# Optimization experiments

Hardware: AMD Instinct MI355X
Metric: run time of the kernel (lower is better)

Reference implementation:

```python
"""One inference step of a hybrid decoder layer stack (DEPTH layers), run on a prompt group and a sample group that share the same weights.

Per layer: xn = RMSNorm(x). A single combined input projection W_in maps xn to
[B | C | h | q | k | v | gate_conv | gate_attn].
Branch A (short gated conv): u = C*h, y_A = W_conv_out(B * dwconv3(u)), causal depthwise width-3 conv.
Branch B (sliding-window GQA, window 128): 16 query heads and 4 kv heads. Logits get a T5 relative-position
bias (32 log buckets per head, one table shared by all layers) and a learned per-head sink in the softmax
denominator, computed in banded 128-query blocks. y_B = W_attn_out(attn).
Merge: m = sigmoid(gate_conv)*y_A + sigmoid(gate_attn)*y_B, then x = x + W_o(m).
Then x = x + SwiGLU(RMSNorm(x)). Output = final RMSNorm.

Inputs:
  x_prompt   (BATCH, SEQ, D_MODEL)           positions 0..SEQ-1
  x_sample   (DEC_BATCH, DEC_SEQ, D_MODEL)   positions PAST_LEN..PAST_LEN+DEC_SEQ-1
  cache_k    (DEPTH, DEC_BATCH, min(WINDOW,PAST_LEN), N_KV_HEADS, HEAD_DIM)  last window keys
  cache_v    (DEPTH, DEC_BATCH, min(WINDOW,PAST_LEN), N_KV_HEADS, HEAD_DIM)  last window values
  state_conv (DEPTH, DEC_BATCH, CONV_WIDTH-1, D_CONV)  last pre-conv rows u = C*h
  weights (see setup_inputs)
Returns (y_prompt, y_sample, new_k_prompt, new_v_prompt, new_conv_prompt, new_k_sample, new_v_sample, new_conv_sample):
  y_prompt        (BATCH, SEQ, D_MODEL)
  y_sample        (DEC_BATCH, DEC_SEQ, D_MODEL)
  new_k_prompt    (DEPTH, BATCH, min(WINDOW,SEQ), N_KV_HEADS, HEAD_DIM)
  new_v_prompt    (DEPTH, BATCH, min(WINDOW,SEQ), N_KV_HEADS, HEAD_DIM)
  new_conv_prompt (DEPTH, BATCH, CONV_WIDTH-1, D_CONV)
  new_k_sample    (DEPTH, DEC_BATCH, min(WINDOW,PAST_LEN), N_KV_HEADS, HEAD_DIM)  updated window buffer
  new_v_sample    (DEPTH, DEC_BATCH, min(WINDOW,PAST_LEN), N_KV_HEADS, HEAD_DIM)
  new_conv_sample (DEPTH, DEC_BATCH, CONV_WIDTH-1, D_CONV)
"""
import math
import jax, jax.numpy as jnp
from jax import lax

D_MODEL = 2048
BATCH = 4
SEQ = 2048
DEPTH = 1
DEC_BATCH = 128
DEC_SEQ = 8
PAST_LEN = 8192

D_CONV = D_MODEL // 2
CONV_WIDTH = 3
HEAD_DIM = 64
N_HEADS = (D_MODEL // 2) // HEAD_DIM
N_KV_HEADS = N_HEADS // 4
GROUP = N_HEADS // N_KV_HEADS
D_ATTN = N_HEADS * HEAD_DIM
D_KV = N_KV_HEADS * HEAD_DIM
WINDOW = 128
NUM_BUCKETS = 32
MAX_DISTANCE = 128
D_FF = -(-8 * D_MODEL // (3 * 256)) * 256
EPS = 1e-6
SPLIT_SIZES = (D_CONV, D_CONV, D_CONV, D_ATTN, D_KV, D_KV, D_MODEL, D_MODEL)
D_IN_PROJ = 3 * D_CONV + D_ATTN + 2 * D_KV + 2 * D_MODEL


def rms_norm(x, g):
    xf = x.astype(jnp.float32)
    y = xf * lax.rsqrt(jnp.mean(xf * xf, axis=-1, keepdims=True) + EPS)
    return (y * g.astype(jnp.float32)).astype(x.dtype)


def t5_bucket(dist):
    dist = jnp.maximum(dist, 0)
    max_exact = NUM_BUCKETS // 2
    ratio = jnp.log(jnp.maximum(dist, 1).astype(jnp.float32) / max_exact) / math.log(MAX_DISTANCE / max_exact)
    large = max_exact + (ratio * (NUM_BUCKETS - max_exact)).astype(jnp.int32)
    large = jnp.minimum(large, NUM_BUCKETS - 1)
    return jnp.where(dist < max_exact, dist, large)


def window_attend(q, k, v, dist, valid, rel_bias, sinks):
    s = jnp.einsum('...qhgd,...shd->...hgqs', q, k).astype(jnp.float32) * (HEAD_DIM ** -0.5)
    bias = rel_bias.astype(jnp.float32)[t5_bucket(dist)]
    bias = jnp.moveaxis(bias, -1, 0).reshape(N_KV_HEADS, GROUP, dist.shape[0], dist.shape[1])
    s = jnp.where(valid, s + bias, -jnp.inf)
    sink = sinks.astype(jnp.float32).reshape(N_KV_HEADS, GROUP, 1, 1)
    m = jnp.maximum(jnp.max(s, axis=-1, keepdims=True), sink)
    p = jnp.exp(s - m)
    p = p / (jnp.sum(p, axis=-1, keepdims=True) + jnp.exp(sink - m))
    return jnp.einsum('...hgqs,...shd->...qhgd', p.astype(v.dtype), v)


def prompt_attention(q, k, v, rel_bias, sinks):
    b, t = q.shape[0], q.shape[1]
    nb = t // WINDOW
    qb = q.reshape(b, nb, WINDOW, N_KV_HEADS, GROUP, HEAD_DIM)
    kc = k.reshape(b, nb, WINDOW, N_KV_HEADS, HEAD_DIM)
    vc = v.reshape(b, nb, WINDOW, N_KV_HEADS, HEAD_DIM)
    kb = jnp.concatenate([jnp.concatenate([jnp.zeros_like(kc[:, :1]), kc[:, :-1]], axis=1), kc], axis=2)
    vb = jnp.concatenate([jnp.concatenate([jnp.zeros_like(vc[:, :1]), vc[:, :-1]], axis=1), vc], axis=2)
    qi = jnp.arange(WINDOW)[:, None]
    kj = jnp.arange(2 * WINDOW)[None, :]
    dist = qi + WINDOW - kj
    in_win = (dist >= 0) & (dist < WINDOW)
    key_pos = jnp.arange(nb)[:, None, None] * WINDOW - WINDOW + kj[None]
    valid = (in_win[None] & (key_pos >= 0))[:, None, None]
    o = window_attend(qb, kb, vb, dist, valid, rel_bias, sinks)
    return o.reshape(b, t, D_ATTN)


def sample_attention(q, k, v, k_win, v_win, rel_bias, sinks):
    b, t = q.shape[0], q.shape[1]
    wc = k_win.shape[1]
    kf = jnp.concatenate([k_win.astype(k.dtype), k], axis=1)
    vf = jnp.concatenate([v_win.astype(v.dtype), v], axis=1)
    dist = jnp.arange(t)[:, None] + wc - jnp.arange(wc + t)[None, :]
    valid = (dist >= 0) & (dist < WINDOW)
    o = window_attend(q.reshape(b, t, N_KV_HEADS, GROUP, HEAD_DIM), kf, vf, dist, valid, rel_bias, sinks)
    return o.reshape(b, t, D_ATTN), kf[:, -wc:], vf[:, -wc:]


def short_conv(u, prev, w):
    t = u.shape[1]
    full = jnp.concatenate([prev.astype(u.dtype), u], axis=1)
    out = w[0] * full[:, 0:t]
    for j in range(1, CONV_WIDTH):
        out = out + w[j] * full[:, j:j + t]
    return out, full[:, -(CONV_WIDTH - 1):]


def decoder_layer(x, conv_prev, k_win, v_win, rel_bias, w_in, w_conv, w_conv_out, sinks,
                  w_attn_out, w_o, g_mix, g_ffn, w_gate, w_up, w_down):
    b, t = x.shape[0], x.shape[1]
    xn = rms_norm(x, g_mix)
    z = xn @ w_in
    parts = []
    start = 0
    for size in SPLIT_SIZES:
        parts.append(z[..., start:start + size])
        start += size
    b_gate, c_gate, h_conv, q, k, v, gate_c, gate_a = parts
    u = c_gate * h_conv
    if conv_prev is None:
        conv_prev = jnp.zeros((b, CONV_WIDTH - 1, D_CONV), x.dtype)
    conv_out, conv_state = short_conv(u, conv_prev, w_conv)
    y_conv = (b_gate * conv_out) @ w_conv_out
    k = k.reshape(b, t, N_KV_HEADS, HEAD_DIM)
    v = v.reshape(b, t, N_KV_HEADS, HEAD_DIM)
    if k_win is None:
        attn = prompt_attention(q, k, v, rel_bias, sinks)
        wc = min(WINDOW, t)
        k_state, v_state = k[:, t - wc:], v[:, t - wc:]
    else:
        attn, k_state, v_state = sample_attention(q, k, v, k_win, v_win, rel_bias, sinks)
    y_attn = attn @ w_attn_out
    merged = jax.nn.sigmoid(gate_c) * y_conv + jax.nn.sigmoid(gate_a) * y_attn
    h = x + merged @ w_o
    hn = rms_norm(h, g_ffn)
    h = h + (jax.nn.silu(hn @ w_gate) * (hn @ w_up)) @ w_down
    return h, conv_state, k_state, v_state


def setup_inputs(seed: int = 0) -> dict:
    key = jax.random.key(seed)
    ks = jax.random.split(key, 20)
    f32 = jnp.float32
    wc = min(WINDOW, PAST_LEN)

    def nrm(k, shape, scale):
        return jax.random.normal(k, shape, f32) * scale

    return {
        'x_prompt': nrm(ks[0], (BATCH, SEQ, D_MODEL), 1.0),
        'x_sample': nrm(ks[1], (DEC_BATCH, DEC_SEQ, D_MODEL), 1.0),
        'cache_k': nrm(ks[2], (DEPTH, DEC_BATCH, wc, N_KV_HEADS, HEAD_DIM), 1.0),
        'cache_v': nrm(ks[3], (DEPTH, DEC_BATCH, wc, N_KV_HEADS, HEAD_DIM), 1.0),
        'state_conv': nrm(ks[4], (DEPTH, DEC_BATCH, CONV_WIDTH - 1, D_CONV), 1.0),
        'rel_bias': nrm(ks[5], (NUM_BUCKETS, N_HEADS), 0.5),
        'w_in': nrm(ks[6], (DEPTH, D_MODEL, D_IN_PROJ), D_MODEL ** -0.5),
        'w_conv': nrm(ks[7], (DEPTH, CONV_WIDTH, D_CONV), CONV_WIDTH ** -0.5),
        'w_conv_out': nrm(ks[8], (DEPTH, D_CONV, D_MODEL), D_CONV ** -0.5),
        'sinks': nrm(ks[9], (DEPTH, N_HEADS), 0.5),
        'w_attn_out': nrm(ks[10], (DEPTH, D_ATTN, D_MODEL), D_ATTN ** -0.5),
        'w_o': nrm(ks[11], (DEPTH, D_MODEL, D_MODEL), D_MODEL ** -0.5),
        'g_mix': 1.0 + nrm(ks[12], (DEPTH, D_MODEL), 0.02),
        'g_ffn': 1.0 + nrm(ks[13], (DEPTH, D_MODEL), 0.02),
        'w_gate': nrm(ks[14], (DEPTH, D_MODEL, D_FF), D_MODEL ** -0.5),
        'w_up': nrm(ks[15], (DEPTH, D_MODEL, D_FF), D_MODEL ** -0.5),
        'w_down': nrm(ks[16], (DEPTH, D_FF, D_MODEL), D_FF ** -0.5),
        'g_final': 1.0 + nrm(ks[17], (D_MODEL,), 0.02),
    }


def reference(x_prompt, x_sample, cache_k, cache_v, state_conv, rel_bias, w_in, w_conv, w_conv_out,
              sinks, w_attn_out, w_o, g_mix, g_ffn, w_gate, w_up, w_down, g_final):
    hp, hs = x_prompt, x_sample
    kp_l, vp_l, cp_l, ks_l, vs_l, cs_l = [], [], [], [], [], []
    for l in range(DEPTH):
        lw = (w_in[l], w_conv[l], w_conv_out[l], sinks[l], w_attn_out[l], w_o[l],
              g_mix[l], g_ffn[l], w_gate[l], w_up[l], w_down[l])
        hp, cp, kp, vp = decoder_layer(hp, None, None, None, rel_bias, *lw)
        hs, cs, ksm, vsm = decoder_layer(hs, state_conv[l], cache_k[l], cache_v[l], rel_bias, *lw)
        kp_l.append(kp); vp_l.append(vp); cp_l.append(cp)
        ks_l.append(ksm); vs_l.append(vsm); cs_l.append(cs)
    y_prompt = rms_norm(hp, g_final)
    y_sample = rms_norm(hs, g_final)
    return (y_prompt, y_sample, jnp.stack(kp_l), jnp.stack(vp_l), jnp.stack(cp_l),
            jnp.stack(ks_l), jnp.stack(vs_l), jnp.stack(cs_l))
```

## Files before the change

kernel.hip:

```cpp
#include <hip/hip_runtime.h>
#include <cstdio>
#include <cstdint>

#ifndef MK_N_LAUNCHES
#define MK_N_LAUNCHES 1
#endif

#define LAS __attribute__((address_space(3)))
#define GAS __attribute__((address_space(1)))
typedef unsigned short bf16_t;
typedef short bf16x8 __attribute__((ext_vector_type(8)));
typedef float f32x4 __attribute__((ext_vector_type(4)));
typedef unsigned u32x4 __attribute__((ext_vector_type(4)));
typedef unsigned u32x2 __attribute__((ext_vector_type(2)));

constexpr int D = 2048, DC = 1024, DA = 1024, DKV = 256, NIN = 8704, FF = 5632, NGU = 2 * FF;
constexpr int MP = 8192, MS = 1024, M = MP + MS;
constexpr int SEQ = 2048, NBATCH = 4, DBATCH = 128, DSEQ = 8, WIN = 128;
constexpr float EPS = 1e-6f;
constexpr size_t OUT_Y = 0, OUT_KP = (size_t)M * D, OUT_VP = OUT_KP + 131072, OUT_CP = OUT_VP + 131072, OUT_KS = OUT_CP + 8192,
                 OUT_VS = OUT_KS + 4194304, OUT_CS = OUT_VS + 4194304, OUT_END = OUT_CS + 262144;
constexpr size_t MiB = 1u << 20;
constexpr size_t WS_CTL = 0, CTL_ZERO_BYTES = 1 * MiB;
constexpr size_t WS_WIN = 1 * MiB, WS_WC = 35 * MiB, WS_WA = 39 * MiB, WS_WO = 43 * MiB, WS_WGU = 51 * MiB, WS_WD = 95 * MiB;
constexpr size_t WS_XN = 117 * MiB, WS_ACONV = WS_XN, WS_ATT = WS_XN + 18 * MiB;
constexpr size_t WS_BG = 153 * MiB, WS_U = 171 * MiB, WS_Q = 189 * MiB, WS_K = 207 * MiB, WS_V = WS_K + (size_t)M * DKV * 2;
constexpr size_t WS_SG1 = 216 * MiB, WS_SG2 = 252 * MiB;
constexpr size_t WS_ACT1 = WS_BG;
constexpr size_t WS_ACT2 = 288 * MiB;
constexpr size_t WS_END = 288 * MiB + (size_t)14 * 256 * FF * 2;
static_assert(WS_V + (size_t)M * DKV * 2 == 216 * MiB && WS_ACT1 + (size_t)22 * 256 * FF * 2 <= 216 * MiB, "ws map");
constexpr int CW_BAR = 4096;
constexpr int CW_ROWSS = 32768;
constexpr int CW_CNT = 16384;
constexpr int CW_TMO = 8;

constexpr int RING_BYTES = 131072;
constexpr int LDSCTL_OFF = RING_BYTES, MISC_OFF = LDSCTL_OFF + 320;
constexpr int LDS_BYTES = 147456;
constexpr int NWAVES = 8;

#define LDS_WAIT() asm volatile("s_waitcnt lgkmcnt(0)" ::: "memory")
#define VM_WAIT() asm volatile("s_waitcnt vmcnt(0)" ::: "memory")
typedef float f32x2_t __attribute__((ext_vector_type(2))); typedef __bf16 bf16x2_t __attribute__((ext_vector_type(2)));
__device__ __forceinline__ unsigned cvt_pk_bf16(float lo, float hi) { const f32x2_t v = {lo, hi}; const bf16x2_t b = __builtin_convertvector(v, bf16x2_t); return __builtin_bit_cast(unsigned, b); }
__device__ __forceinline__ float bf_lo(unsigned w) { return __builtin_bit_cast(float, w << 16); }
__device__ __forceinline__ float bf_hi(unsigned w) { return __builtin_bit_cast(float, w & 0xffff0000u); }
__device__ __forceinline__ float fsigmoid(float x) { return __builtin_amdgcn_rcpf(1.0f + __expf(-x)); }
__device__ __forceinline__ float wave_sum(float v) {
#pragma unroll
    for (int o = 1; o < 64; o <<= 1) v += __shfl_xor(v, o);
    return v;
}

namespace pg8 {
constexpr int BM = 256, BK = 64, HALF = 128, HTB = HALF * BK * 2, STAGE_BYTES = 8 * HTB, NXCD = 8, WGM = 8;
__host__ __device__ __forceinline__ int lds_byte(int r, int c) { const int st = (r >> 4) * 2 + (c >> 5), rr = r & 15, cc = c & 31, ob = rr * 64 + cc * 2; return st * 1024 + (ob ^ (((ob >> 9) & 1) << 5)); }
__host__ __device__ __forceinline__ void stage_rc(int b, int& R, int& C) { const int st = b / 1024, sb = b % 1024, swz = sb ^ (((sb >> 9) & 1) << 5); R = (st >> 1) * 16 + swz / 64; C = (st & 1) * 32 + (swz % 64) / 2; }
__host__ __device__ __forceinline__ int perm32(int rho) { const int n = rho >> 4, i = rho & 15; return 8 * (i >> 2) + 4 * n + (i & 3); }

struct Unit { int pm, pn, aux; };
struct OrderMap {
    int nM, nN, nwg, G, c;
    __device__ __forceinline__ void init(int nM_, int nN_, int G_, int c_) { nM = nM_; nN = nN_; nwg = nM * nN; G = G_; c = c_; }
    __device__ __forceinline__ bool tile(int i, int& pm, int& pn) const {
        const long L = (long)i * G + c; if (L >= nwg) return false;
        int wgid = (int)L; { const int q = nwg / NXCD, r = nwg % NXCD, xcd = wgid % NXCD, off = wgid / NXCD; wgid = (xcd < r ? xcd * (q + 1) : r * (q + 1) + (xcd - r) * q) + off; }
// ... 134 lines not shown
        else if (pn == 17) { dst = Vb; ld = DKV; col0 = 0; side = 2; }
        else if (pn < 26) { dst = SG1; ld = D; col0 = 256 * (pn - 18); sig = true; }
        else { dst = SG2; ld = D; col0 = 256 * (pn - 26); sig = true; }
#pragma unroll
        for (int ai = 0; ai < 2; ++ai)
#pragma unroll
            for (int m = 0; m < 4; ++m) {
                const int row = row0 + ai * HALF + m * 16;
                bool st = false; size_t sidx = 0;
                if (side) {
                    if (row < MP) { const int t = row & (SEQ - 1); st = t >= SEQ - WIN; sidx = (side == 1 ? OUT_KP : OUT_VP) + (size_t)((row >> 11) * WIN + (t - (SEQ - WIN))) * DKV; }
                    else { const int s = row - MP; st = true; sidx = (side == 1 ? OUT_KS : OUT_VS) + (size_t)((s >> 3) * WIN + (WIN - DSEQ) + (s & 7)) * DKV; }
                }
#pragma unroll
                for (int bj = 0; bj < 2; ++bj) {
                    f32x4 v0 = acc[ai][bj][m][0], v1 = acc[ai][bj][m][1];
                    if (st) { *(f32x4*)(out + sidx + bj * HALF + cl) = v0; *(f32x4*)(out + sidx + bj * HALF + cl + 4) = v1; }
                    if (sig) {
#pragma unroll
                        for (int j = 0; j < 4; ++j) { v0[j] = fsigmoid(v0[j]); v1[j] = fsigmoid(v1[j]); }
                    } else { v0 = v0 * sc; v1 = v1 * sc; }
                    *(u32x4*)(dst + (size_t)row * ld + col0 + bj * HALF + cl) = pack8(v0, v1);
                }
            }
    }
};
enum { K_MIX0 = 0, K_MIX1 = 1, K_WO = 2, K_GU = 3, K_DN0 = 4, K_DN1 = 5 };
struct SU { int kind, pm, pn; };
struct SParams { const char* a; const char* b; int nt; unsigned pitch2; unsigned* dep; unsigned need; unsigned* pub; };
struct StreamCtx {
    const char *ACONV, *ATT, *WC, *WA, *MERGED, *WO, *HB, *WGU, *ACT1, *ACT2, *WD; unsigned* cnt;
};
constexpr int ACT_SPLIT_PM = 22;
constexpr int CNT_MIX = 0, CNT_WO = 1, CNT_GU = 2;
struct StreamSched {
    int x, r; StreamCtx c;
    __device__ __forceinline__ static void tile8(int x, int t, int& pm, int& pn) {
        if (t < 32) { pm = x + 8 * (t & 3); pn = t >> 2; } else { const int s = 4 * x + (t - 32); pm = 32 + (s >> 3); pn = s & 7; } }
    __device__ __forceinline__ bool next(int k, SU& u) const {
        const int nmix = (r < 4) ? 2 : 1;
        int e, aux = 0;
        if (k < 2 * nmix) { e = r + 32 * (k >> 1); aux = k & 1; } else e = r + 32 * (k - nmix);
        if (e >= 342) return false;
        if (e < 36) { u.kind = aux ? K_MIX1 : K_MIX0; tile8(x, e, u.pm, u.pn); }
        else if (e < 72) { u.kind = K_WO; tile8(x, e - 36, u.pm, u.pn); }
        else if (e < 270) { const int q = e - 72; u.kind = K_GU;
            if (q < 160) { const int w = q & 31; u.pm = x + 8 * (w & 3); u.pn = 8 * (q >> 5) + (w >> 2); }
            else if (q < 176) { const int w = q - 160; u.pm = x + 8 * (w & 3); u.pn = 40 + (w >> 2); }
            else { const int sidx = 22 * x + (q - 176); u.pm = 32 + sidx / 44; u.pn = sidx % 44; } }
        else { const int q = e - 270; u.kind = (q & 1) ? K_DN1 : K_DN0; tile8(x, q >> 1, u.pm, u.pn); }
        return true;
    }
    __device__ __forceinline__ void params(const SU& u, SParams& p) const {
        p.dep = nullptr; p.need = 0; p.pub = nullptr;
        switch (u.kind) {
        case K_MIX0: p.a = c.ACONV + (size_t)u.pm * (256 * DC * 2); p.b = c.WC + (size_t)u.pn * (256 * DC * 2); p.nt = DC / 64; p.pitch2 = DC * 2; break;
        case K_MIX1: p.a = c.ATT + (size_t)u.pm * (256 * DA * 2); p.b = c.WA + (size_t)u.pn * (256 * DA * 2); p.nt = DA / 64; p.pitch2 = DA * 2; p.pub = c.cnt + (CNT_MIX * 36 + u.pm) * 64; break;
        case K_WO: p.a = c.MERGED + (size_t)u.pm * (256 * D * 2); p.b = c.WO + (size_t)u.pn * (256 * D * 2); p.nt = D / 64; p.pitch2 = D * 2;
            p.dep = c.cnt + (CNT_MIX * 36 + u.pm) * 64; p.need = 64; p.pub = c.cnt + (CNT_WO * 36 + u.pm) * 64; break;
        case K_GU: p.a = c.HB + (size_t)u.pm * (256 * D * 2); p.b = c.WGU + (size_t)u.pn * (256 * D * 2); p.nt = D / 64; p.pitch2 = D * 2;
            p.dep = c.cnt + (CNT_WO * 36 + u.pm) * 64; p.need = 64; p.pub = c.cnt + (CNT_GU * 36 + u.pm) * 64; break;
        default: { const int h = (u.kind == K_DN1);
            p.a = (u.pm < ACT_SPLIT_PM ? c.ACT1 + (size_t)u.pm * (256 * FF * 2) : c.ACT2 + (size_t)(u.pm - ACT_SPLIT_PM) * (256 * FF * 2)) + h * (FF);
            p.b = c.WD + (size_t)u.pn * (256 * FF * 2) + h * (FF); p.nt = FF / 128; p.pitch2 = FF * 2;
            p.dep = c.cnt + (CNT_GU * 36 + u.pm) * 64; p.need = 352; } break;
        }
    }
};
__device__ __forceinline__ bool stream_poll_once(unsigned* dep, unsigned need) {
    const bool ok = (unsigned)__builtin_amdgcn_readfirstlane(__hip_atomic_load(dep, __ATOMIC_RELAXED, __HIP_MEMORY_SCOPE_AGENT)) >= need;
    if (ok) { __builtin_amdgcn_fence(__ATOMIC_ACQUIRE, "agent"); asm volatile("s_waitcnt vmcnt(0)" ::: "memory"); }
    return ok;
}
__device__ __forceinline__ void stream_poll_block(unsigned* dep, unsigned need, unsigned* tmo) {
    unsigned spins = 0;
    while ((unsigned)__builtin_amdgcn_readfirstlane(__hip_atomic_load(dep, __ATOMIC_RELAXED, __HIP_MEMORY_SCOPE_AGENT)) < need) {
        __builtin_amdgcn_s_sleep(2);
        if ((++spins & 1023u) == 0u) { if (__hip_atomic_load(tmo, __ATOMIC_RELAXED, __HIP_MEMORY_SCOPE_AGENT) != 0u) break; if (spins > (1u << 21)) { __hip_atomic_store(tmo, 1u, __ATOMIC_RELAXED, __HIP_MEMORY_SCOPE_AGENT); break; } }
    }
    __builtin_amdgcn_fence(__ATOMIC_ACQUIRE, "agent"); asm volatile("s_waitcnt vmcnt(0)" ::: "memory");
}
__device__ __forceinline__ __amdgpu_buffer_rsrc_t mk_rsrc(const void* p) { return __builtin_amdgcn_make_buffer_rsrc(const_cast<void*>(p), 0, 0x7fffffff, 0x00020000); }
__device__ __forceinline__ void st16_wt(__amdgpu_buffer_rsrc_t rs, unsigned off, u32x4 v) { __builtin_amdgcn_raw_buffer_store_b128(v, rs, off, 0, 16); }

struct EpiStream {
    bf16_t *SG1, *SG2;
    const float *xp, *xs; float* H; float* rowss; bf16_t *ACT1, *ACT2;
    __device__ __forceinline__ bool keep(const SU& u) const { return u.kind == K_MIX0; }
    __device__ __forceinline__ void operator()(f32x4 (&acc)[2][2][4][2], const SU& u, int wr, int wc, int fr, int fq) const {
        const int row0 = u.pm * BM + wr * 64 + fr, cl = wc * 32 + 8 * fq;
        if (u.kind == K_MIX0) {
            const size_t o0 = (size_t)row0 * D + u.pn * BM + cl; const bf16_t* g2 = SG2 + o0; const bf16_t* g1 = SG1 + o0;
#pragma unroll
            for (int s = 0; s < 8; ++s) { const int ai = s >> 2, m = s & 3; const size_t off = (size_t)(ai * HALF + m * 16) * D;
#pragma unroll
                for (int bj = 0; bj < 2; ++bj) {
                    f32x4 a0, a1, c0, c1; unpack8(*(const u32x4*)(g2 + off + bj * HALF), a0, a1); unpack8(*(const u32x4*)(g1 + off + bj * HALF), c0, c1);
#pragma unroll
// ... 23 lines not shown
            WO_LD(0, 0);
#pragma unroll
            for (int s = 0; s < 8; ++s) { const int ai = s >> 2, m = s & 3; const unsigned off = (unsigned)(ai * HALF + m * 16) * D;
                if (s + 1 < 8) WO_LD(s + 1, (s + 1) & 1);
                const f32x4 h00 = xv[s & 1][0] + acc[ai][0][m][0], h01 = xv[s & 1][1] + acc[ai][0][m][1], h10 = xv[s & 1][2] + acc[ai][1][m][0], h11 = xv[s & 1][3] + acc[ai][1][m][1];
                st16_wt(rb, obf + off * 2u, pack8(h00, h01)); st16_wt(rb, obf + (off + HALF) * 2u, pack8(h10, h11));
                float ss = (h00[0] * h00[0] + h00[1] * h00[1]) + (h00[2] * h00[2] + h00[3] * h00[3]) + (h01[0] * h01[0] + h01[1] * h01[1]) + (h01[2] * h01[2] + h01[3] * h01[3])
                         + (h10[0] * h10[0] + h10[1] * h10[1]) + (h10[2] * h10[2] + h10[3] * h10[3]) + (h11[0] * h11[0] + h11[1] * h11[1]) + (h11[2] * h11[2] + h11[3] * h11[3]);
                ss += __shfl_xor(ss, 16); ss += __shfl_xor(ss, 32);
                if (fq == 0) __hip_atomic_fetch_add(rsum + ai * HALF + m * 16, ss, __ATOMIC_RELAXED, __HIP_MEMORY_SCOPE_AGENT);
            }
#undef WO_LD
        } else if (u.kind == K_GU) {
            const int ch = 128 * u.pn + cl;
            float rstd[8];
#pragma unroll
            for (int s = 0; s < 8; ++s) rstd[s] = __hip_atomic_load(rowss + row0 + (s >> 2) * HALF + (s & 3) * 16, __ATOMIC_RELAXED, __HIP_MEMORY_SCOPE_AGENT);
#pragma unroll
            for (int s = 0; s < 8; ++s) rstd[s] = __builtin_amdgcn_rsqf(rstd[s] * (1.0f / D) + EPS);
            const bool lo = u.pm < ACT_SPLIT_PM;
            const __amdgpu_buffer_rsrc_t ra = mk_rsrc(lo ? ACT1 : ACT2);
            const unsigned oa = (unsigned)(((size_t)(row0 - (lo ? 0 : ACT_SPLIT_PM * BM)) * FF + ch) * 2);
#pragma unroll
            for (int s = 0; s < 8; ++s) { const int ai = s >> 2, m = s & 3; const float rr = rstd[s];
                f32x4 o[2];
#pragma unroll
                for (int n = 0; n < 2; ++n)
#pragma unroll
                    for (int j = 0; j < 4; ++j) { const float g = acc[ai][0][m][n][j] * rr, up = acc[ai][1][m][n][j] * rr; o[n][j] = g * fsigmoid(g) * up; }
                st16_wt(ra, oa + (unsigned)(ai * HALF + m * 16) * (FF * 2), pack8(o[0], o[1]));
            }
        } else if (u.kind == K_DN0) {
            const size_t o0 = (size_t)row0 * D + u.pn * BM + cl;
            const bf16_t* hb = SG2 + o0; float* hp = H + o0;
            u32x4 hv[2][2];
            hv[0][0] = *(const u32x4*)(hb); hv[0][1] = *(const u32x4*)(hb + HALF);
#pragma unroll
            for (int s = 0; s < 8; ++s) { const int ai = s >> 2, m = s & 3; const size_t off = (size_t)(ai * HALF + m * 16) * D;
                if (s + 1 < 8) { const size_t off2 = (size_t)(((s + 1) >> 2) * HALF + ((s + 1) & 3) * 16) * D;
                    hv[(s + 1) & 1][0] = *(const u32x4*)(hb + off2); hv[(s + 1) & 1][1] = *(const u32x4*)(hb + off2 + HALF); }
#pragma unroll
                for (int bj = 0; bj < 2; ++bj) { f32x4 a0, a1; unpack8(hv[s & 1][bj], a0, a1);
                    *(f32x4*)(hp + off + bj * HALF) = a0 + acc[ai][bj][m][0]; *(f32x4*)(hp + off + bj * HALF + 4) = a1 + acc[ai][bj][m][1]; }
            }
        } else {
            bf16_t* pb = SG1 + (size_t)row0 * D + u.pn * BM + cl;
#pragma unroll
            for (int s = 0; s < 8; ++s) { const int ai = s >> 2, m = s & 3; const size_t off = (size_t)(ai * HALF + m * 16) * D;
#pragma unroll
                for (int bj = 0; bj < 2; ++bj) *(u32x4*)(pb + off + bj * HALF) = pack8(acc[ai][bj][m][0], acc[ai][bj][m][1]); }
        }
    }
};

template <class Epi, class Sched>
__device__ __forceinline__ void gemm_stream(LAS unsigned char* lds, volatile LAS unsigned* flagw, const Sched& S, const Epi& E, unsigned* tmo) {
    const int tid = threadIdx.x, wid = __builtin_amdgcn_readfirstlane(tid >> 6), lane = tid & 63, wr = wid >> 2, wc = wid & 3, fr = lane & 15, fq = lane >> 4;
    int R0, C0; stage_rc(tid * 16, R0, C0); const int Rb0 = (R0 & ~31) + perm32(R0 & 31);
    const size_t kstep = (size_t)(BK * 2);
    const unsigned ldsw = (unsigned)wid * 1024u;
    const int aoff = lds_byte(wr * 64 + fr, fq * 8), boff = lds_byte(wc * 32 + fr, fq * 8);
#define PG8_SA(b, h) (((b) * 2 + (h)) * HTB)
#define PG8_SB(b, h) ((4 + (b) * 2 + (h)) * HTB)
#define PG8_STAGE(bufoff, gbase, voff, rstep) do { \
        __builtin_amdgcn_global_load_lds((const unsigned*)((const char*)(gbase) + (voff)), (LAS unsigned*)(lds + (bufoff) + ldsw), 16, 0, 0); \
        __builtin_amdgcn_global_load_lds((const unsigned*)((const char*)(gbase) + (rstep) + (voff)), (LAS unsigned*)(lds + (bufoff) + ldsw + 8192), 16, 0, 0); } while (0)
#define PG8_LDA(dst, b, h) do { _Pragma("unroll") for (int m = 0; m < 4; ++m) _Pragma("unroll") for (int k = 0; k < 2; ++k) dst[m][k] = *(const LAS bf16x8*)(lds + PG8_SA(b, h) + aoff + m * 2048 + k * 1024); } while (0)
#define PG8_LDB(dst, b, h) do { _Pragma("unroll") for (int n = 0; n < 2; ++n) _Pragma("unroll") for (int k = 0; k < 2; ++k) dst[n][k] = *(const LAS bf16x8*)(lds + PG8_SB(b, h) + boff + n * 2048 + k * 1024); } while (0)
#define PG8_MMA(ai, bj, At, Bt) do { __builtin_amdgcn_s_setprio(1); _Pragma("unroll") for (int m = 0; m < 4; ++m) _Pragma("unroll") for (int n = 0; n < 2; ++n) _Pragma("unroll") for (int k = 0; k < 2; ++k) \
        acc[ai][bj][m][n] = __builtin_amdgcn_mfma_f32_16x16x32_bf16(Bt[n][k], At[m][k], acc[ai][bj][m][n], 0, 0, 0); __builtin_amdgcn_s_setprio(0); } while (0)
#define PG8_WAIT_V(n) asm volatile("s_waitcnt vmcnt(" #n ")" ::: "memory")
#define PG8_WAIT_L(n) asm volatile("s_waitcnt lgkmcnt(" #n ")" ::: "memory")
#define PG8_BAR __builtin_amdgcn_s_barrier()
#define PG8_SCHED __builtin_amdgcn_sched_barrier(0)
#define PG8_ZERO_ACC() do { _Pragma("unroll") for (int a = 0; a < 2; ++a) _Pragma("unroll") for (int b = 0; b < 2; ++b) _Pragma("unroll") for (int m = 0; m < 4; ++m) _Pragma("unroll") for (int n = 0; n < 2; ++n) acc[a][b][m][n] = (f32x4){0.f, 0.f, 0.f, 0.f}; } while (0)
    SU cur, nxt; SParams pc, pq; int ui = 0;
    if (!S.next(0, cur)) return;
    S.params(cur, pc);
    f32x4 acc[2][2][4][2];
    PG8_ZERO_ACC();
    bf16x8 At[4][2], B0[2][2], B1[2][2];
    unsigned known0 = 0u, known1 = 0u, known2 = 0u, known3 = 0u;
#define PG8_KNOWN(idx) ((((idx) < 32 ? known0 : (idx) < 64 ? known1 : (idx) < 96 ? known2 : known3) >> ((idx) & 31)) & 1u)
// ... 151 lines not shown
static __device__ const unsigned char T5_BUCKET[128] = {
    0, 1, 2, 3, 4, 5, 6, 7, 8, 9, 10, 11, 12, 13, 14, 15, 16, 16, 16, 17, 17, 18, 18, 18, 19, 19, 19, 20, 20, 20, 20, 21, 21, 21, 21, 22, 22, 22, 22, 22, 23, 23, 23, 23, 23, 23,
    24, 24, 24, 24, 24, 24, 25, 25, 25, 25, 25, 25, 25, 26, 26, 26, 26, 26, 26, 26, 26, 27, 27, 27, 27, 27, 27, 27, 27, 27, 27, 28, 28, 28, 28, 28, 28, 28, 28, 28, 28,
    29, 29, 29, 29, 29, 29, 29, 29, 29, 29, 29, 29, 30, 30, 30, 30, 30, 30, 30, 30, 30, 30, 30, 30, 30, 30, 31, 31, 31, 31, 31, 31, 31, 31, 31, 31, 31, 31, 31, 31, 31};

constexpr int P0_PITCH = 520;
struct P0Item { const float* W; bf16_t* WT; const float* gk; int K, N, k0, n0, dr; };
__device__ __forceinline__ bool p0_decode(const Args& a, unsigned char* ws, int it, P0Item& q) {
    constexpr int T_IN = (D / 128) * (NIN / 128), T_C = (DC / 128) * (D / 128), T_A = T_C, T_O = (D / 128) * (D / 128), T_G = (D / 128) * (FF / 128), T_U = T_G, T_D = (FF / 128) * (D / 128);
    int r = it; q.gk = nullptr;
    if (r < T_IN) { const int nb = NIN / 128; q.W = a.w_in; q.WT = (bf16_t*)(ws + WS_WIN); q.K = D; q.N = NIN; q.k0 = 128 * (r / nb); q.n0 = 128 * (r % nb);
        const int n0 = q.n0; q.dr = n0 < 1024 ? n0 : n0 < 2048 ? 1024 + 2 * (n0 - 1024) : n0 < 3072 ? 1024 + 2 * (n0 - 2048) + 128 : n0; return true; } r -= T_IN;
    if (r < T_C) { const int nb = D / 128; q.W = a.w_conv_out; q.WT = (bf16_t*)(ws + WS_WC); q.K = DC; q.N = D; q.k0 = 128 * (r / nb); q.n0 = 128 * (r % nb); q.dr = q.n0; return true; } r -= T_C;
    if (r < T_A) { const int nb = D / 128; q.W = a.w_attn_out; q.WT = (bf16_t*)(ws + WS_WA); q.K = DA; q.N = D; q.k0 = 128 * (r / nb); q.n0 = 128 * (r % nb); q.dr = q.n0; return true; } r -= T_A;
    if (r < T_O) { const int nb = D / 128; q.W = a.w_o; q.WT = (bf16_t*)(ws + WS_WO); q.K = D; q.N = D; q.k0 = 128 * (r / nb); q.n0 = 128 * (r % nb); q.dr = q.n0; return true; } r -= T_O;
    if (r < T_G) { const int nb = FF / 128; q.W = a.w_gate; q.WT = (bf16_t*)(ws + WS_WGU); q.gk = a.g_ffn; q.K = D; q.N = FF; q.k0 = 128 * (r / nb); q.n0 = 128 * (r % nb); q.dr = 2 * q.n0; return true; } r -= T_G;
    if (r < T_U) { const int nb = FF / 128; q.W = a.w_up; q.WT = (bf16_t*)(ws + WS_WGU); q.gk = a.g_ffn; q.K = D; q.N = FF; q.k0 = 128 * (r / nb); q.n0 = 128 * (r % nb); q.dr = 2 * q.n0 + 128; return true; } r -= T_U;
    if (r < T_D) { const int nb = D / 128; q.W = a.w_down; q.WT = (bf16_t*)(ws + WS_WD); q.K = FF; q.N = D; q.k0 = 128 * (r / nb); q.n0 = 128 * (r % nb); q.dr = q.n0; return true; }
    return false;
}
__device__ __forceinline__ void p0_load(const P0Item& q, int tid, f32x4 (&v)[8]) {
    const int c4 = tid & 31, kr = tid >> 5;
#pragma unroll
    for (int i = 0; i < 4; ++i) { const int k = q.k0 + 2 * (kr + 16 * i); const float* p = q.W + (size_t)k * q.N + q.n0 + 4 * c4;
        v[2 * i] = *(const f32x4*)p; v[2 * i + 1] = *(const f32x4*)(p + q.N);
        if (q.gk) { const float g0 = q.gk[k], g1 = q.gk[k + 1]; v[2 * i] = v[2 * i] * g0; v[2 * i + 1] = v[2 * i + 1] * g1; } }
}
__device__ __forceinline__ void p0_prologue(const Frame& F, const Args& a) {
    unsigned char* ws = a.ws;
    LAS unsigned char* T2 = F.lds;
    const int tid = F.tid;
    constexpr int NITEMS = (D / 128) * (NIN / 128) + 2 * (DC / 128) * (D / 128) + (D / 128) * (D / 128) + 2 * (D / 128) * (FF / 128) + (FF / 128) * (D / 128);
    { float* rs = (float*)((unsigned*)(ws + WS_CTL) + CW_ROWSS); for (int i = F.vcu * (NWAVES * 64) + tid; i < M; i += F.G * (NWAVES * 64)) rs[i] = 0.f;
      if (blockIdx.x == 0 && tid < 3 * 36) ((unsigned*)(ws + WS_CTL))[CW_CNT + tid * 64] = 0u; }
    P0Item q, qn; f32x4 v[8];
    int it = F.vcu; bool have = p0_decode(a, ws, it, q);
    if (have) p0_load(q, tid, v);
    while (have) {
        { const int c4 = tid & 31, kr = tid >> 5;
#pragma unroll
          for (int i = 0; i < 4; ++i) { u32x4 w; w.x = cvt_pk_bf16(v[2 * i][0], v[2 * i + 1][0]); w.y = cvt_pk_bf16(v[2 * i][1], v[2 * i + 1][1]); w.z = cvt_pk_bf16(v[2 * i][2], v[2 * i + 1][2]); w.w = cvt_pk_bf16(v[2 * i][3], v[2 * i + 1][3]);
              LAS unsigned char* tp = T2 + (kr + 16 * i) * P0_PITCH + c4 * 16; *(LAS u32x2*)tp = (u32x2){w.x, w.y}; *(LAS u32x2*)(tp + 8) = (u32x2){w.z, w.w}; } }
        __syncthreads();
        it += F.G; const bool hn = p0_decode(a, ws, it, qn);
        if (hn) p0_load(qn, tid, v);
        { const int k8 = tid & 15, nr = tid >> 4;
#pragma unroll
          for (int i = 0; i < 4; ++i) { const int n = nr + 32 * i; LAS const unsigned char* p = T2 + (4 * k8) * P0_PITCH + n * 4;
              u32x4 o; o.x = *(LAS const unsigned*)(p); o.y = *(LAS const unsigned*)(p + P0_PITCH); o.z = *(LAS const unsigned*)(p + 2 * P0_PITCH); o.w = *(LAS const unsigned*)(p + 3 * P0_PITCH);
              *(u32x4*)(q.WT + (size_t)(q.dr + n) * q.K + q.k0 + 8 * k8) = o; } }
        __syncthreads();
        q = qn; have = hn;
    }
    const int gw = F.vcu * NWAVES + F.wave, NGW = F.G * NWAVES;
    bf16_t* XN = (bf16_t*)(ws + WS_XN);
    for (int m = gw; m < M; m += NGW) {
        const float* xrow = (m < MP) ? a.x_prompt + (size_t)m * D : a.x_sample + (size_t)(m - MP) * D;
        const f32x4* xr = (const f32x4*)xrow + F.lane; const f32x4* gr = (const f32x4*)a.g_mix + F.lane;
        f32x4 xv[8]; float s = 0.f;
#pragma unroll
        for (int j = 0; j < 8; ++j) { xv[j] = xr[64 * j]; s += (xv[j][0] * xv[j][0] + xv[j][1] * xv[j][1]) + (xv[j][2] * xv[j][2] + xv[j][3] * xv[j][3]); }
        const float rstd = __builtin_amdgcn_rsqf(wave_sum(s) * (1.0f / D) + EPS);
        u32x2* o8 = (u32x2*)(XN + (size_t)m * D) + F.lane;
#pragma unroll
        for (int j = 0; j < 8; ++j) { const f32x4 g = gr[64 * j]; u32x2 w; w.x = cvt_pk_bf16(xv[j][0] * rstd * g[0], xv[j][1] * rstd * g[1]); w.y = cvt_pk_bf16(xv[j][2] * rstd * g[2], xv[j][3] * rstd * g[3]); o8[64 * j] = w; }
    }
}
// ... 126 lines not shown
        __syncthreads();
        if (wave < 2) {
            const int t = l15 & 7, hl = 2 * wave + (l15 >> 3), head = kvh * 4 + hl;
            const size_t row = (size_t)MP + b * DSEQ + t;
            const bf16_t* qp = Qb + row * DA + head * 64 + 8 * g;
            const bf16x8 q0 = *(const bf16x8*)qp, q1 = *(const bf16x8*)(qp + 32);
            attn_group(lds, 0, q0, q1, t + WIN, 0, hl, ATT + row * DA + head * 64, lane);
        }
    }
    __syncthreads();
    {
        const bf16_t* U = (const bf16_t*)(ws + WS_U); const bf16_t* Bg = (const bf16_t*)(ws + WS_BG); bf16_t* AC = (bf16_t*)(ws + WS_ACONV);
        for (int id = blockIdx.x * (NWAVES * 64) + tid; id < M * (DC / 8); id += F.G * (NWAVES * 64)) {
            const int row = id >> 7, c = (id & 127) * 8;
            f32x4 u2a, u2b, u1a, u1b, u0a, u0b, ba, bb;
            pg8::unpack8(*(const u32x4*)(U + (size_t)row * DC + c), u0a, u0b);
            pg8::unpack8(*(const u32x4*)(Bg + (size_t)row * DC + c), ba, bb);
            int t; const float* st = nullptr;
            if (row < MP) t = row & (SEQ - 1); else { const int s = row - MP; t = s & 7; st = a.state_conv + (size_t)(s >> 3) * 2 * DC + c; }
            if (t >= 1) pg8::unpack8(*(const u32x4*)(U + (size_t)(row - 1) * DC + c), u1a, u1b);
            else if (st) { u1a = *(const f32x4*)(st + DC); u1b = *(const f32x4*)(st + DC + 4); }
            else { u1a = (f32x4){0.f, 0.f, 0.f, 0.f}; u1b = u1a; }
            if (t >= 2) pg8::unpack8(*(const u32x4*)(U + (size_t)(row - 2) * DC + c), u2a, u2b);
            else if (st) { const float* p = st + (t == 1 ? DC : 0); u2a = *(const f32x4*)p; u2b = *(const f32x4*)(p + 4); }
            else { u2a = (f32x4){0.f, 0.f, 0.f, 0.f}; u2b = u2a; }
            const f32x4 w0a = *(const f32x4*)(a.w_conv + c), w0b = *(const f32x4*)(a.w_conv + c + 4), w1a = *(const f32x4*)(a.w_conv + DC + c), w1b = *(const f32x4*)(a.w_conv + DC + c + 4),
                        w2a = *(const f32x4*)(a.w_conv + 2 * DC + c), w2b = *(const f32x4*)(a.w_conv + 2 * DC + c + 4);
            const f32x4 oa = ba * (w0a * u2a + w1a * u1a + w2a * u0a), ob = bb * (w0b * u2b + w1b * u1b + w2b * u0b);
            *(u32x4*)(AC + (size_t)row * DC + c) = pg8::pack8(oa, ob);
        }
    }
}

__device__ __forceinline__ void p7_final_norm(const Frame& F, const Args& a) {
    const int gw = F.vcu * NWAVES + F.wave, NGW = F.G * NWAVES;
    for (int m = gw; m < M; m += NGW) {
        f32x4* xr = (f32x4*)(a.out + OUT_Y + (size_t)m * D) + F.lane; const f32x4* gr = (const f32x4*)a.g_final + F.lane;
        f32x4 v[8]; float s = 0.f;
        const u32x2* pr = (const u32x2*)((const bf16_t*)(a.ws + WS_SG1) + (size_t)m * D) + F.lane;
#pragma unroll
        for (int j = 0; j < 8; ++j) { const u32x2 pw = pr[64 * j]; v[j] = xr[64 * j] + (f32x4){bf_lo(pw.x), bf_hi(pw.x), bf_lo(pw.y), bf_hi(pw.y)}; s += (v[j][0] * v[j][0] + v[j][1] * v[j][1]) + (v[j][2] * v[j][2] + v[j][3] * v[j][3]); }
        const float rstd = __builtin_amdgcn_rsqf(wave_sum(s) * (1.0f / D) + EPS);
#pragma unroll
        for (int j = 0; j < 8; ++j) xr[64 * j] = v[j] * rstd * gr[64 * j];
    }
}

constexpr int N_PHASES = 5;
__global__ void __launch_bounds__(NWAVES * 64, 2) fwd_kernel(Args args) {
    extern __shared__ __attribute__((aligned(16))) unsigned char lds_raw[];
    Frame F;
    F.lds = (LAS unsigned char*)lds_raw;
    F.tid = threadIdx.x; F.lane = F.tid & 63; F.wave = __builtin_amdgcn_readfirstlane(F.tid >> 6);
    F.G = gridDim.x; { const int bx = blockIdx.x; F.vcu = (F.G % 8 == 0) ? (bx % 8) * (F.G / 8) + bx / 8 : bx; }
    unsigned char* ws = args.ws;
    unsigned* ctl = (unsigned*)(ws + WS_CTL);
    volatile LAS unsigned* MISC = (volatile LAS unsigned*)(F.lds + MISC_OFF);
    for (int u = F.tid; u < (LDS_BYTES - LDSCTL_OFF) / 4; u += NWAVES * 64) ((LAS unsigned*)(F.lds + LDSCTL_OFF))[u] = 0u;
    __syncthreads();
    XcdBarrier bar; bar.bar = ctl + CW_BAR; bar.x = 0; bar.st = nullptr;
    if (MK_N_LAUNCHES == 1) bar = xcd_barrier_post(ctl + CW_BAR, MISC + 8);
    const int lo = args.ph_lo, hi = args.ph_hi;
#define IN(k) (lo <= (k) && (k) < hi)
#define SEAM(k) do { if (IN(k) && IN((k) + 1)) xcd_barrier(bar); } while (0)
    float* rowss = (float*)(ctl + CW_ROWSS);

#ifndef REP0
#define REP0 1
#endif
#ifndef REP2
#define REP2 1
#endif
    if (IN(0)) { for (int rep = 0; rep < REP0; ++rep) { p0_prologue(F, args); SEAM(0); } }
    if (IN(1)) {
        pg8::SchedG S; S.o.init(M / 256, NIN / 256, F.G, (int)blockIdx.x); S.A = (const char*)(ws + WS_XN); S.B = (const char*)(ws + WS_WIN); S.tstep = (size_t)256 * D * 2;
        pg8::EpiIn E{(bf16_t*)(ws + WS_BG), (bf16_t*)(ws + WS_U), (bf16_t*)(ws + WS_Q), (bf16_t*)(ws + WS_K), (bf16_t*)(ws + WS_V), (bf16_t*)(ws + WS_SG1), (bf16_t*)(ws + WS_SG2), args.out};
        pg8::gemm_phase(F.lds, D, S, E);
        SEAM(1);
    }
    if (IN(2)) { for (int rep = 0; rep < REP2; ++rep) { p2_attention_conv(F, args); SEAM(2); } }
    if (IN(3)) {
        pg8::StreamSched S; S.x = F.vcu >> 5; S.r = F.vcu & 31;
        S.c.ACONV = (const char*)(ws + WS_ACONV); S.c.ATT = (const char*)(ws + WS_ATT); S.c.WC = (const char*)(ws + WS_WC); S.c.WA = (const char*)(ws + WS_WA);
        S.c.MERGED = (const char*)(ws + WS_SG1); S.c.WO = (const char*)(ws + WS_WO); S.c.HB = (const char*)(ws + WS_SG2); S.c.WGU = (const char*)(ws + WS_WGU);
        S.c.ACT1 = (const char*)(ws + WS_ACT1); S.c.ACT2 = (const char*)(ws + WS_ACT2); S.c.WD = (const char*)(ws + WS_WD); S.c.cnt = ctl + CW_CNT;
        pg8::EpiStream E{(bf16_t*)(ws + WS_SG1), (bf16_t*)(ws + WS_SG2), args.x_prompt, args.x_sample, args.out + OUT_Y, rowss, (bf16_t*)(ws + WS_ACT1), (bf16_t*)(ws + WS_ACT2)};
        pg8::gemm_stream(F.lds, MISC + 16, S, E, ctl + CW_TMO);
        SEAM(3);
    }
    if (IN(4)) { p7_final_norm(F, args); }
#undef IN
#undef SEAM
}

extern "C" void kernel_launch(void* const* d_in, const int* in_sizes, int n_in, void* d_out, int out_size, void* d_ws, size_t ws_size, hipStream_t stream) {
    static int grid = 0;
    if (grid == 0) {
        if (n_in != 18 || (size_t)out_size != OUT_END || ws_size < WS_END) { fprintf(stderr, "kernel_launch: unexpected shapes: n_in %d out %d ws %zu (need %zu)\n", n_in, out_size, ws_size, (size_t)WS_END); grid = -1; return; }
        int dev = 0, cus = 0, per_cu = 0;
        if (hipGetDevice(&dev) != hipSuccess || hipDeviceGetAttribute(&cus, hipDeviceAttributeMultiprocessorCount, dev) != hipSuccess) { grid = -1; return; }
        if (hipFuncSetAttribute((const void*)fwd_kernel, hipFuncAttributeMaxDynamicSharedMemorySize, LDS_BYTES) != hipSuccess) { fprintf(stderr, "kernel_launch: hipFuncSetAttribute failed\n"); grid = -1; return; }
        if (hipOccupancyMaxActiveBlocksPerMultiprocessor(&per_cu, (const void*)fwd_kernel, NWAVES * 64, LDS_BYTES) != hipSuccess || per_cu < 1) { fprintf(stderr, "kernel_launch: occupancy query says %d blocks per CU\n", per_cu); per_cu = 1; }
        (void)hipGetLastError();
        grid = cus;
    }
    if (grid < 0) return;
    (void)hipMemsetAsync((char*)d_ws + WS_CTL, 0, CTL_ZERO_BYTES, stream);
    Args a{};
    a.x_prompt = (const float*)d_in[0]; a.x_sample = (const float*)d_in[1]; a.cache_k = (const float*)d_in[2]; a.cache_v = (const float*)d_in[3]; a.state_conv = (const float*)d_in[4];
    a.rel_bias = (const float*)d_in[5]; a.w_in = (const float*)d_in[6]; a.w_conv = (const float*)d_in[7]; a.w_conv_out = (const float*)d_in[8]; a.sinks = (const float*)d_in[9];
    a.w_attn_out = (const float*)d_in[10]; a.w_o = (const float*)d_in[11]; a.g_mix = (const float*)d_in[12]; a.g_ffn = (const float*)d_in[13]; a.w_gate = (const float*)d_in[14];
    a.w_up = (const float*)d_in[15]; a.w_down = (const float*)d_in[16]; a.g_final = (const float*)d_in[17];
    a.out = (float*)d_out; a.ws = (unsigned char*)d_ws;
    if (MK_N_LAUNCHES == 1) {
        a.ph_lo = 0; a.ph_hi = N_PHASES;
        void* kargs[] = {&a};
        hipError_t e = hipLaunchCooperativeKernel((const void*)fwd_kernel, dim3(grid), dim3(NWAVES * 64), kargs, LDS_BYTES, stream);
        if (e != hipSuccess) fprintf(stderr, "kernel_launch: cooperative launch failed: %s (grid %d)\n", hipGetErrorString(e), grid);
    } else {
        for (int p = 0; p < N_PHASES; ++p) {
            a.ph_lo = p; a.ph_hi = p + 1;
            hipLaunchKernelGGL(fwd_kernel, dim3(grid), dim3(NWAVES * 64), LDS_BYTES, stream, a);
        }
// ... 3 lines not shown
```

Measured before the change: 1.156 ms.

## Replace final grid barrier with ticketed per-row-block final norm overlapping down-proj

Removes the grid-wide barrier before the final RMSNorm phase. The down-projection tiles now publish per-row-block completion counters, and blocks that finish streaming take tickets to normalise 32-row chunks as soon as their row block is done. Down-proj epilogues now write bf16 through buffer stores (write-through) instead of f32 residual stores, and the down-proj tile order is changed so row blocks complete earlier. In exchange it adds atomic ticket traffic, spin-polling, and bf16 rounding of the residual sum before the norm.

New measurement: 1.133 ms. 2.0% less time.

```diff
diff --git a/kernel.hip b/kernel.hip
--- a/kernel.hip
+++ b/kernel.hip
@@ -33,6 +33,7 @@
 constexpr int CW_BAR = 4096;
 constexpr int CW_ROWSS = 32768;
 constexpr int CW_CNT = 16384;
+constexpr int CW_TICKET = 12288;
 constexpr int CW_TMO = 8;
 
 constexpr int RING_BYTES = 131072;
@@ -233,7 +234,7 @@
     const char *ACONV, *ATT, *WC, *WA, *MERGED, *WO, *HB, *WGU, *ACT1, *ACT2, *WD; unsigned* cnt;
 };
 constexpr int ACT_SPLIT_PM = 22;
-constexpr int CNT_MIX = 0, CNT_WO = 1, CNT_GU = 2;
+constexpr int CNT_MIX = 0, CNT_WO = 1, CNT_GU = 2, CNT_DN = 3;
 struct StreamSched {
     int x, r; StreamCtx c;
     __device__ __forceinline__ static void tile8(int x, int t, int& pm, int& pn) {
@@ -249,7 +250,8 @@
             if (q < 160) { const int w = q & 31; u.pm = x + 8 * (w & 3); u.pn = 8 * (q >> 5) + (w >> 2); }
             else if (q < 176) { const int w = q - 160; u.pm = x + 8 * (w & 3); u.pn = 40 + (w >> 2); }
             else { const int sidx = 22 * x + (q - 176); u.pm = 32 + sidx / 44; u.pn = sidx % 44; } }
-        else { const int q = e - 270; u.kind = (q & 1) ? K_DN1 : K_DN0; tile8(x, q >> 1, u.pm, u.pn); }
+        else { const int q = e - 270, t = q >> 1; u.kind = (q & 1) ? K_DN1 : K_DN0;
+            if (t < 32) { u.pm = x + 8 * (t >> 3); u.pn = t & 7; } else tile8(x, t, u.pm, u.pn); }
         return true;
     }
     __device__ __forceinline__ void params(const SU& u, SParams& p) const {
@@ -264,7 +266,7 @@
         default: { const int h = (u.kind == K_DN1);
             p.a = (u.pm < ACT_SPLIT_PM ? c.ACT1 + (size_t)u.pm * (256 * FF * 2) : c.ACT2 + (size_t)(u.pm - ACT_SPLIT_PM) * (256 * FF * 2)) + h * (FF);
             p.b = c.WD + (size_t)u.pn * (256 * FF * 2) + h * (FF); p.nt = FF / 128; p.pitch2 = FF * 2;
-            p.dep = c.cnt + (CNT_GU * 36 + u.pm) * 64; p.need = 352; } break;
+            p.dep = c.cnt + (CNT_GU * 36 + u.pm) * 64; p.need = 352; p.pub = c.cnt + (CNT_DN * 36 + u.pm) * 64; } break;
         }
     }
 };
@@ -354,23 +356,23 @@
             }
         } else if (u.kind == K_DN0) {
             const size_t o0 = (size_t)row0 * D + u.pn * BM + cl;
-            const bf16_t* hb = SG2 + o0; float* hp = H + o0;
+            const bf16_t* hb = SG2 + o0; const __amdgpu_buffer_rsrc_t rh = mk_rsrc(SG2); const unsigned oh = (unsigned)o0 * 2u;
             u32x4 hv[2][2];
             hv[0][0] = *(const u32x4*)(hb); hv[0][1] = *(const u32x4*)(hb + HALF);
 #pragma unroll
-            for (int s = 0; s < 8; ++s) { const int ai = s >> 2, m = s & 3; const size_t off = (size_t)(ai * HALF + m * 16) * D;
+            for (int s = 0; s < 8; ++s) { const int ai = s >> 2, m = s & 3; const unsigned off = (unsigned)(ai * HALF + m * 16) * D;
                 if (s + 1 < 8) { const size_t off2 = (size_t)(((s + 1) >> 2) * HALF + ((s + 1) & 3) * 16) * D;
                     hv[(s + 1) & 1][0] = *(const u32x4*)(hb + off2); hv[(s + 1) & 1][1] = *(const u32x4*)(hb + off2 + HALF); }
 #pragma unroll
                 for (int bj = 0; bj < 2; ++bj) { f32x4 a0, a1; unpack8(hv[s & 1][bj], a0, a1);
-                    *(f32x4*)(hp + off + bj * HALF) = a0 + acc[ai][bj][m][0]; *(f32x4*)(hp + off + bj * HALF + 4) = a1 + acc[ai][bj][m][1]; }
+                    st16_wt(rh, oh + (off + bj * HALF) * 2u, pack8(a0 + acc[ai][bj][m][0], a1 + acc[ai][bj][m][1])); }
             }
         } else {
-            bf16_t* pb = SG1 + (size_t)row0 * D + u.pn * BM + cl;
-#pragma unroll
-            for (int s = 0; s < 8; ++s) { const int ai = s >> 2, m = s & 3; const size_t off = (size_t)(ai * HALF + m * 16) * D;
-#pragma unroll
-                for (int bj = 0; bj < 2; ++bj) *(u32x4*)(pb + off + bj * HALF) = pack8(acc[ai][bj][m][0], acc[ai][bj][m][1]); }
+            const __amdgpu_buffer_rsrc_t rp = mk_rsrc(SG1); const unsigned op = (unsigned)((size_t)row0 * D + u.pn * BM + cl) * 2u;
+#pragma unroll
+            for (int s = 0; s < 8; ++s) { const int ai = s >> 2, m = s & 3; const unsigned off = (unsigned)(ai * HALF + m * 16) * D;
+#pragma unroll
+                for (int bj = 0; bj < 2; ++bj) st16_wt(rp, op + (off + bj * HALF) * 2u, pack8(acc[ai][bj][m][0], acc[ai][bj][m][1])); }
         }
     }
 };
@@ -588,7 +590,8 @@
     const int tid = F.tid;
     constexpr int NITEMS = (D / 128) * (NIN / 128) + 2 * (DC / 128) * (D / 128) + (D / 128) * (D / 128) + 2 * (D / 128) * (FF / 128) + (FF / 128) * (D / 128);
     { float* rs = (float*)((unsigned*)(ws + WS_CTL) + CW_ROWSS); for (int i = F.vcu * (NWAVES * 64) + tid; i < M; i += F.G * (NWAVES * 64)) rs[i] = 0.f;
-      if (blockIdx.x == 0 && tid < 3 * 36) ((unsigned*)(ws + WS_CTL))[CW_CNT + tid * 64] = 0u; }
+      if (blockIdx.x == 0 && tid < 4 * 36) ((unsigned*)(ws + WS_CTL))[CW_CNT + tid * 64] = 0u;
+      if (blockIdx.x == 0 && tid == 4 * 36) ((unsigned*)(ws + WS_CTL))[CW_TICKET] = 0u; }
     P0Item q, qn; f32x4 v[8];
     int it = F.vcu; bool have = p0_decode(a, ws, it, q);
     if (have) p0_load(q, tid, v);
@@ -781,21 +784,34 @@
     }
 }
 
-__device__ __forceinline__ void p7_final_norm(const Frame& F, const Args& a) {
-    const int gw = F.vcu * NWAVES + F.wave, NGW = F.G * NWAVES;
-    for (int m = gw; m < M; m += NGW) {
-        f32x4* xr = (f32x4*)(a.out + OUT_Y + (size_t)m * D) + F.lane; const f32x4* gr = (const f32x4*)a.g_final + F.lane;
-        f32x4 v[8]; float s = 0.f;
-        const u32x2* pr = (const u32x2*)((const bf16_t*)(a.ws + WS_SG1) + (size_t)m * D) + F.lane;
-#pragma unroll
-        for (int j = 0; j < 8; ++j) { const u32x2 pw = pr[64 * j]; v[j] = xr[64 * j] + (f32x4){bf_lo(pw.x), bf_hi(pw.x), bf_lo(pw.y), bf_hi(pw.y)}; s += (v[j][0] * v[j][0] + v[j][1] * v[j][1]) + (v[j][2] * v[j][2] + v[j][3] * v[j][3]); }
-        const float rstd = __builtin_amdgcn_rsqf(wave_sum(s) * (1.0f / D) + EPS);
-#pragma unroll
-        for (int j = 0; j < 8; ++j) xr[64 * j] = v[j] * rstd * gr[64 * j];
-    }
-}
-
-constexpr int N_PHASES = 5;
+__device__ __forceinline__ void norm_tail(const Frame& F, const Args& a, unsigned* ctl, volatile LAS unsigned* slot) {
+    for (;;) {
+        __syncthreads();
+        if (F.tid == 0) *slot = __hip_atomic_fetch_add(ctl + CW_TICKET, 1u, __ATOMIC_RELAXED, __HIP_MEMORY_SCOPE_AGENT);
+        __syncthreads();
+        const unsigned t = (unsigned)__builtin_amdgcn_readfirstlane((int)*slot);
+        if (t >= (unsigned)(M / 32)) break;
+        const int pm = (int)(t >> 3), sb = (int)(t & 7);
+        if (F.wave == 0) pg8::stream_poll_block(ctl + CW_CNT + (pg8::CNT_DN * 36 + pm) * 64, 128u, ctl + CW_TMO);
+        __syncthreads();
+#pragma unroll 1
+        for (int i = 0; i < 4; ++i) {
+            const int m = pm * 256 + sb * 32 + F.wave * 4 + i;
+            f32x4* xr = (f32x4*)(a.out + OUT_Y + (size_t)m * D) + F.lane; const f32x4* gr = (const f32x4*)a.g_final + F.lane;
+            const u32x2* pr = (const u32x2*)((const bf16_t*)(a.ws + WS_SG1) + (size_t)m * D) + F.lane;
+            const u32x2* hr = (const u32x2*)((const bf16_t*)(a.ws + WS_SG2) + (size_t)m * D) + F.lane;
+            f32x4 v[8]; float s = 0.f;
+#pragma unroll
+            for (int j = 0; j < 8; ++j) { const u32x2 pw = pr[64 * j], hw = hr[64 * j];
+                v[j] = (f32x4){bf_lo(hw.x), bf_hi(hw.x), bf_lo(hw.y), bf_hi(hw.y)} + (f32x4){bf_lo(pw.x), bf_hi(pw.x), bf_lo(pw.y), bf_hi(pw.y)}; s += (v[j][0] * v[j][0] + v[j][1] * v[j][1]) + (v[j][2] * v[j][2] + v[j][3] * v[j][3]); }
+            const float rstd = __builtin_amdgcn_rsqf(wave_sum(s) * (1.0f / D) + EPS);
+#pragma unroll
+            for (int j = 0; j < 8; ++j) xr[64 * j] = v[j] * rstd * gr[64 * j];
+        }
+    }
+}
+
+constexpr int N_PHASES = 4;
 __global__ void __launch_bounds__(NWAVES * 64, 2) fwd_kernel(Args args) {
     extern __shared__ __attribute__((aligned(16))) unsigned char lds_raw[];
     Frame F;
@@ -835,9 +851,9 @@
         S.c.ACT1 = (const char*)(ws + WS_ACT1); S.c.ACT2 = (const char*)(ws + WS_ACT2); S.c.WD = (const char*)(ws + WS_WD); S.c.cnt = ctl + CW_CNT;
         pg8::EpiStream E{(bf16_t*)(ws + WS_SG1), (bf16_t*)(ws + WS_SG2), args.x_prompt, args.x_sample, args.out + OUT_Y, rowss, (bf16_t*)(ws + WS_ACT1), (bf16_t*)(ws + WS_ACT2)};
         pg8::gemm_stream(F.lds, MISC + 16, S, E, ctl + CW_TMO);
-        SEAM(3);
-    }
-    if (IN(4)) { p7_final_norm(F, args); }
+        norm_tail(F, args, ctl, MISC + 24);
+    }
+
 #undef IN
 #undef SEAM
 }
```
